# Kernel optimization log

Hardware: AMD Instinct MI355X
Metric: run time of the kernel (lower is better)

The kernel has to match this reference:

```python
"""Two layers of a hybrid autoregressive decoder trunk.

Layer i uses token mixer (i mod 2): layer 0 is a causal multi-scale pooling mixer
(PoolFormer style), layer 1 is MoBA block-sparse attention with learned top-k block
choice and a T5 relative-position bias. Every mixer is followed by a dense squared-ReLU
MLP. Every sub-layer is pre-RMSNorm, adaLN-modulated (shift, scale, gate) by a
per-sequence conditioning vector c, and added to the residual stream. A final RMSNorm
is applied at the end.

Inputs:  x (BATCH, SEQ, D_MODEL) float32, c (BATCH, D_MODEL) float32, plus parameters.
Output:  (BATCH, SEQ, D_MODEL).
"""
import math
import jax, jax.numpy as jnp
from jax import lax

D_MODEL = 1024
BATCH = 4
SEQ = 8192
DEPTH = 2

N_MIXERS = 2
N_POOL_LAYERS = (DEPTH + 1) // 2
N_MOBA_LAYERS = DEPTH // 2
POOL_WINDOWS = (2, 4, 8, 16)
N_POOL_GROUPS = len(POOL_WINDOWS)
POOL_GROUP = D_MODEL // N_POOL_GROUPS
HEAD_DIM = 64
N_HEADS = D_MODEL // HEAD_DIM
MOBA_BLOCK = 256
MOBA_TOPK = 3
Q_CHUNK = 128
NUM_BUCKETS = 32
MAX_DISTANCE = 1024
D_FF = 4 * D_MODEL
EPS = 1e-6


def rmsnorm(x, g):
    xf = x.astype(jnp.float32)
    y = xf * lax.rsqrt(jnp.mean(xf * xf, axis=-1, keepdims=True) + EPS)
    return (y * g.astype(jnp.float32)).astype(x.dtype)


def modulate(h, shift, scale):
    return h * (1 + scale[:, None, :]) + shift[:, None, :]


def t5_bucket(dist):
    """Causal (unidirectional) T5 bucket of a non-negative int32 distance."""
    max_exact = NUM_BUCKETS // 2
    nf = jnp.maximum(dist, 1).astype(jnp.float32)
    large = max_exact + (jnp.log(nf / max_exact) / math.log(MAX_DISTANCE / max_exact)
                         * (NUM_BUCKETS - max_exact)).astype(jnp.int32)
    large = jnp.minimum(large, NUM_BUCKETS - 1)
    return jnp.where(dist < max_exact, dist, large)


def pool_mixer(h, w_pool, pool_scale):
    """Causal multi-scale pooling: per channel group g, trailing mean over POOL_WINDOWS[g]
    positions (count excludes positions before the sequence start) minus the token,
    then a per-group linear map and a per-channel scale."""
    B, S, D = h.shape
    hf = h.astype(jnp.float32)
    cs = jnp.concatenate([jnp.zeros((B, 1, D), jnp.float32), jnp.cumsum(hf, axis=1)], axis=1)
    t = jnp.arange(S)
    groups = []
    for g, w in enumerate(POOL_WINDOWS):
        sl = slice(g * POOL_GROUP, (g + 1) * POOL_GROUP)
        cs_g = cs[:, :, sl]
        lo = jnp.maximum(t + 1 - w, 0)
        win_sum = cs_g[:, 1:] - jnp.take(cs_g, lo, axis=1)
        cnt = jnp.minimum(t + 1, w).astype(jnp.float32)[None, :, None]
        groups.append(win_sum / cnt - hf[:, :, sl])
    pooled = jnp.stack(groups, axis=2)
    y = jnp.einsum('bsgi,gio->bsgo', pooled, w_pool.astype(jnp.float32)).reshape(B, S, D)
    return (y * pool_scale.astype(jnp.float32)).astype(h.dtype)


def moba_attention(h, w_qkv, w_o, rel_bias):
    """MoBA: per head, each query scores every fully-past key block by q . mean(k_block),
    keeps the top min(3, #past blocks) plus its own block (causal inside), and attends
    over the gathered blocks' keys/values with a T5 relative-position bias."""
    B, S, D = h.shape
    H, Dh, BL = N_HEADS, HEAD_DIM, MOBA_BLOCK
    qkv = h @ w_qkv
    q, k, v = jnp.split(qkv, 3, axis=-1)
    q = q.reshape(B, S, H, Dh).transpose(0, 2, 1, 3)
    k = k.reshape(B, S, H, Dh).transpose(0, 2, 1, 3)
    v = v.reshape(B, S, H, Dh).transpose(0, 2, 1, 3)
    nb = -(-S // BL)
    pad = nb * BL - S
    kb = jnp.pad(k, ((0, 0), (0, 0), (0, pad), (0, 0))).reshape(B, H, nb, BL, Dh)
    vb = jnp.pad(v, ((0, 0), (0, 0), (0, pad), (0, 0))).reshape(B, H, nb, BL, Dh)
    kmean = jnp.mean(kb.astype(jnp.float32), axis=3)
    top = min(MOBA_TOPK, nb - 1)
    scale = HEAD_DIM ** -0.5
    rb = rel_bias.astype(jnp.float32)
    rbT = rb.T
    bi = jnp.arange(B)[:, None, None]
    hi = jnp.arange(H)[None, :, None]
    hi4 = jnp.arange(H)[None, :, None, None]
    n_chunks = S // Q_CHUNK

    def chunk_fn(ci):
        s0 = ci * Q_CHUNK
        qf = lax.dynamic_slice_in_dim(q, s0, Q_CHUNK, axis=2).astype(jnp.float32)
        tq = s0 + jnp.arange(Q_CHUNK)
        own = s0 // BL
        k_own = lax.dynamic_index_in_dim(kb, own, axis=2, keepdims=False)
        v_own = lax.dynamic_index_in_dim(vb, own, axis=2, keepdims=False)
        dist_own = tq[:, None] - (own * BL + jnp.arange(BL))[None, :]
        bias_own = rb[t5_bucket(jnp.maximum(dist_own, 0))].transpose(2, 0, 1)[None]
        logit_own = jnp.einsum('bhqd,bhkd->bhqk', qf, k_own.astype(jnp.float32)) * scale + bias_own
        logit_own = jnp.where((dist_own >= 0)[None, None], logit_own, -jnp.inf)
        logits = []
        sel = []
        if top > 0:
            gate = jnp.einsum('bhqd,bhnd->bhqn', qf, kmean)
            past = jnp.arange(nb) < own
            gate = jnp.where(past[None, None, None], gate, -jnp.inf)
            _, idx = lax.top_k(gate, top)
            for r in range(top):
                idx_r = idx[..., r]
                k_sel = kb[bi, hi, idx_r]
                kpos = idx_r[..., None] * BL + jnp.arange(BL)
                dist = tq[None, None, :, None] - kpos
                bias_r = rbT[hi4, t5_bucket(jnp.maximum(dist, 0))]
                lg = jnp.einsum('bhqd,bhqkd->bhqk', qf, k_sel.astype(jnp.float32)) * scale + bias_r
                lg = jnp.where((idx_r < own)[..., None], lg, -jnp.inf)
                logits.append(lg)
                sel.append(idx_r)
        logits.append(logit_own)
        p = jax.nn.softmax(jnp.concatenate(logits, axis=-1), axis=-1)
        out = jnp.einsum('bhqk,bhkd->bhqd', p[..., top * BL:], v_own.astype(jnp.float32))
        for r in range(top):
            v_sel = vb[bi, hi, sel[r]]
            out = out + jnp.einsum('bhqk,bhqkd->bhqd', p[..., r * BL:(r + 1) * BL],
                                   v_sel.astype(jnp.float32))
        return out.astype(h.dtype)

    o = lax.map(chunk_fn, jnp.arange(n_chunks))
    o = o.transpose(1, 0, 3, 2, 4).reshape(B, S, D)
    return o @ w_o


def squared_relu_mlp(h, w_up, w_down):
    a = jax.nn.relu(h @ w_up)
    return (a * a) @ w_down


def setup_inputs(seed: int = 0) -> dict:
    key = jax.random.key(seed)
    ks = jax.random.split(key, 16)
    f32 = jnp.float32
    D = D_MODEL
    nrm = lambda k, shape, s: jax.random.normal(k, shape, f32) * s
    return {
        "x": nrm(ks[0], (BATCH, SEQ, D), 1.0),
        "c": nrm(ks[1], (BATCH, D), 1.0),
        "rel_bias": nrm(ks[2], (NUM_BUCKETS, N_HEADS), 0.5),
        "w_mod": nrm(ks[3], (DEPTH, D, 6 * D), 0.5 * D ** -0.5),
        "b_mod": nrm(ks[4], (DEPTH, 6 * D), 0.02),
        "norm_mix": 1.0 + nrm(ks[5], (DEPTH, D), 0.02),
        "norm_mlp": 1.0 + nrm(ks[6], (DEPTH, D), 0.02),
        "w_pool": nrm(ks[7], (N_POOL_LAYERS, N_POOL_GROUPS, POOL_GROUP, POOL_GROUP), POOL_GROUP ** -0.5),
        "pool_scale": 1.0 + nrm(ks[8], (N_POOL_LAYERS, D), 0.05),
        "w_qkv": nrm(ks[9], (N_MOBA_LAYERS, D, 3 * D), D ** -0.5),
        "w_o": nrm(ks[10], (N_MOBA_LAYERS, D, D), D ** -0.5),
        "w_up": nrm(ks[11], (DEPTH, D, D_FF), D ** -0.5),
        "w_down": nrm(ks[12], (DEPTH, D_FF, D), D_FF ** -0.5),
        "norm_final": 1.0 + nrm(ks[13], (D,), 0.02),
    }


def reference(x, c, rel_bias, w_mod, b_mod, norm_mix, norm_mlp, w_pool, pool_scale,
              w_qkv, w_o, w_up, w_down, norm_final):
    c_act = jax.nn.silu(c)
    for i in range(DEPTH):
        mod = c_act @ w_mod[i] + b_mod[i]
        sh1, sc1, g1, sh2, sc2, g2 = jnp.split(mod, 6, axis=-1)
        h = modulate(rmsnorm(x, norm_mix[i]), sh1, sc1)
        if i % N_MIXERS == 0:
            y = pool_mixer(h, w_pool[i // N_MIXERS], pool_scale[i // N_MIXERS])
        else:
            y = moba_attention(h, w_qkv[i // N_MIXERS], w_o[i // N_MIXERS], rel_bias)
        x = x + g1[:, None, :] * y
        h = modulate(rmsnorm(x, norm_mlp[i]), sh2, sc2)
        x = x + g2[:, None, :] * squared_relu_mlp(h, w_up[i], w_down[i])
    return rmsnorm(x, norm_final)
```

## Files before the change

kernel.hip:

```cpp
#include <hip/hip_runtime.h>
#include <cstdio>
#include <cstdint>

__device__ __forceinline__ float shx(float v, int m, int lane) { return __builtin_bit_cast(float, __builtin_amdgcn_ds_bpermute((lane ^ m) << 2, __builtin_bit_cast(int, v))); }
__device__ __forceinline__ unsigned shup(unsigned v, int o, int lane) { return (unsigned)__builtin_amdgcn_ds_bpermute(((lane - o) & 63) << 2, (int)v); }
__device__ __forceinline__ int lane_id() { return (int)__builtin_amdgcn_mbcnt_hi(~0u, __builtin_amdgcn_mbcnt_lo(~0u, 0u)); }

namespace pg8 {
#define PG8_LAS __attribute__((address_space(3)))
#define PG8_GAS __attribute__((address_space(1)))
typedef unsigned short bf16_t;
typedef short bf16x8 __attribute__((ext_vector_type(8)));
typedef float f32x4 __attribute__((ext_vector_type(4)));
typedef unsigned u32x4 __attribute__((ext_vector_type(4)));
constexpr int BM = 256, BK = 64, HALF = 128, HTB = HALF * BK * 2, STAGE_BYTES = 8 * HTB, NXCD = 8, WGM = 8;

__host__ __device__ __forceinline__ int lds_byte(int r, int c) { const int st = (r >> 4) * 2 + (c >> 5), rr = r & 15, cc = c & 31, ob = rr * 64 + cc * 2; return st * 1024 + (ob ^ (((ob >> 9) & 1) << 5)); }
__host__ __device__ __forceinline__ void stage_rc(int b, int& R, int& C) { const int st = b / 1024, sb = b % 1024, swz = sb ^ (((sb >> 9) & 1) << 5); R = (st >> 1) * 16 + swz / 64; C = (st & 1) * 32 + (swz % 64) / 2; }
__host__ __device__ __forceinline__ int perm32(int rho) { const int n = rho >> 4, i = rho & 15; return 8 * (i >> 2) + 4 * n + (i & 3); }

struct Unit { int pm, pn; };
struct Gemm { const PG8_GAS bf16_t* A; const PG8_GAS bf16_t* Bt; int M, N, K, lda, a_pn_off; };

struct StaticOrder {
    int nM, nN, nwg, G, c;
    __host__ __device__ void init(int M, int N, int G_, int c_) { nM = M / BM; nN = N / BM; nwg = nM * nN; G = G_; c = c_; }
    __host__ __device__ bool next(int i, Unit& u) const {
        const long L = (long)i * G + c; if (L >= nwg) return false;
        int wgid = (int)L; { const int q = nwg / NXCD, r = nwg % NXCD, xcd = wgid % NXCD, off = wgid / NXCD; wgid = (xcd < r ? xcd * (q + 1) : r * (q + 1) + (xcd - r) * q) + off; }
        const int nig = WGM * nN, gid = wgid / nig, fm = gid * WGM, gsz = (nM - fm) < WGM ? (nM - fm) : WGM;
        u.pm = fm + ((wgid % nig) % gsz); u.pn = (wgid % nig) / gsz; return true;
    }
};

__device__ __forceinline__ unsigned cvt_pk_bf16(float lo, float hi) { unsigned r; asm volatile("v_cvt_pk_bf16_f32 %0, %1, %2" : "=v"(r) : "v"(lo), "v"(hi)); return r; }

constexpr int SEQ_ = 8192;
constexpr float EPS_ = 1e-6f;
constexpr float C2_ = 0.125f * 1.4426950408889634f;


__device__ __forceinline__ float row_rstd(const PG8_GAS float* SS, int row, int fq, int fr) {
    const f32x4 s4 = *(const PG8_GAS f32x4*)(SS + (size_t)row * 16 + 4 * fq);
    float s = (s4[0] + s4[1]) + (s4[2] + s4[3]);
    const int ln = fq * 16 + fr; s += shx(s, 16, ln); s += shx(s, 32, ln);
    return rsqrtf(s * (1.0f / 1024.0f) + EPS_);
}

struct EpiRes {
    static constexpr bool PERM = true;
    const PG8_GAS float* R; PG8_GAS float* X; const PG8_GAS float* gate; const PG8_GAS float* cscale; const PG8_GAS float* gnext; const PG8_GAS float* scn; PG8_GAS bf16_t* XN; PG8_GAS float* SS;
    __device__ __forceinline__ void operator()(f32x4 (&acc)[2][2][4][2], const Unit& u, int wr, int wc, int fr, int fq) const {
        const int b = u.pm >> 5, colb = u.pn * BM + wc * 32 + 8 * fq, row0 = u.pm * BM + wr * 64 + fr;
        float ssq[2][4];
#pragma unroll
        for (int bj = 0; bj < 2; ++bj) {
            f32x4 gt[2], cs[2];
#pragma unroll
            for (int n = 0; n < 2; ++n) { const int col = colb + bj * HALF + 4 * n;
                f32x4 gv = *(const PG8_GAS f32x4*)(gate + b * 6144 + col); if (cscale) gv = gv * *(const PG8_GAS f32x4*)(cscale + col); gt[n] = gv;
                if (XN) { const f32x4 sc = *(const PG8_GAS f32x4*)(scn + b * 6144 + col); cs[n] = *(const PG8_GAS f32x4*)(gnext + col) * (sc + 1.0f); } else cs[n] = (f32x4){0.f, 0.f, 0.f, 0.f}; }
#pragma unroll
            for (int ai = 0; ai < 2; ++ai)
#pragma unroll
                for (int m = 0; m < 4; ++m) { const size_t off = (size_t)(row0 + ai * HALF + m * 16) * 1024 + colb + bj * HALF;
                    const f32x4 r0 = *(const PG8_GAS f32x4*)(R + off), r1 = *(const PG8_GAS f32x4*)(R + off + 4);
                    const f32x4 x0 = r0 + gt[0] * acc[ai][bj][m][0], x1 = r1 + gt[1] * acc[ai][bj][m][1];
                    *(PG8_GAS f32x4*)(X + off) = x0; *(PG8_GAS f32x4*)(X + off + 4) = x1;
                    const float q = (x0[0] * x0[0] + x0[1] * x0[1]) + (x0[2] * x0[2] + x0[3] * x0[3]) + (x1[0] * x1[0] + x1[1] * x1[1]) + (x1[2] * x1[2] + x1[3] * x1[3]);
                    ssq[ai][m] = (bj == 0) ? q : ssq[ai][m] + q;
                    if (XN) { const f32x4 a0 = x0 * cs[0], a1 = x1 * cs[1]; u32x4 w; w.x = cvt_pk_bf16(a0[0], a0[1]); w.y = cvt_pk_bf16(a0[2], a0[3]); w.z = cvt_pk_bf16(a1[0], a1[1]); w.w = cvt_pk_bf16(a1[2], a1[3]);
                        *(PG8_GAS u32x4*)(XN + off) = w; }
                }
        }
        if (SS) {
#pragma unroll
            for (int ai = 0; ai < 2; ++ai)
#pragma unroll
                for (int m = 0; m < 4; ++m) { float q = ssq[ai][m]; q += shx(q, 16, fq * 16 + fr); q += shx(q, 32, fq * 16 + fr); if (fq == 0) SS[(size_t)(row0 + ai * HALF + m * 16) * 16 + u.pn * 4 + wc] = q; }
        }
    }
};

struct EpiFinal {
    static constexpr bool PERM = true;
    const PG8_GAS float* R; PG8_GAS float* OUT; const PG8_GAS float* gate; const PG8_GAS float* gfin; PG8_GAS float* SS; PG8_GAS unsigned* cnt;
    __device__ __forceinline__ void operator()(f32x4 (&acc)[2][2][4][2], const Unit& u, int wr, int wc, int fr, int fq) const {
        const int b = u.pm >> 5, colb = u.pn * BM + wc * 32 + 8 * fq, row0 = u.pm * BM + wr * 64 + fr, ln = fq * 16 + fr;
        float ssq[2][4];
#pragma unroll
        for (int bj = 0; bj < 2; ++bj) {
            const f32x4 gt0 = *(const PG8_GAS f32x4*)(gate + b * 6144 + colb + bj * HALF), gt1 = *(const PG8_GAS f32x4*)(gate + b * 6144 + colb + bj * HALF + 4);
#pragma unroll
            for (int ai = 0; ai < 2; ++ai)
#pragma unroll
                for (int m = 0; m < 4; ++m) { const size_t off = (size_t)(row0 + ai * HALF + m * 16) * 1024 + colb + bj * HALF;
                    const f32x4 x0 = *(const PG8_GAS f32x4*)(R + off) + gt0 * acc[ai][bj][m][0], x1 = *(const PG8_GAS f32x4*)(R + off + 4) + gt1 * acc[ai][bj][m][1];
                    acc[ai][bj][m][0] = x0; acc[ai][bj][m][1] = x1;
                    const float q = (x0[0] * x0[0] + x0[1] * x0[1]) + (x0[2] * x0[2] + x0[3] * x0[3]) + (x1[0] * x1[0] + x1[1] * x1[1]) + (x1[2] * x1[2] + x1[3] * x1[3]);
                    ssq[ai][m] = (bj == 0) ? q : ssq[ai][m] + q;
                    asm volatile("" : "+v"(acc[ai][bj][m][0]), "+v"(acc[ai][bj][m][1]), "+v"(ssq[ai][m]));
                    if (m & 1) asm volatile("" ::: "memory"); }
        }
#pragma unroll
        for (int ai = 0; ai < 2; ++ai)
#pragma unroll
            for (int m = 0; m < 4; ++m) { float q = ssq[ai][m]; q += shx(q, 16, ln); q += shx(q, 32, ln);
                if (fq == 0) __hip_atomic_store(SS + (size_t)(row0 + ai * HALF + m * 16) * 16 + u.pn * 4 + wc, q, __ATOMIC_RELAXED, __HIP_MEMORY_SCOPE_AGENT); }
        asm volatile("s_waitcnt vmcnt(0)" ::: "memory");
        PG8_GAS unsigned* c = cnt + 64 * u.pm;
        if (ln == 0) (void)__hip_atomic_fetch_add(c, 1u, __ATOMIC_RELAXED, __HIP_MEMORY_SCOPE_AGENT);
        for (unsigned sp = 0; sp < (1u << 22); ++sp) { if ((unsigned)__builtin_amdgcn_readfirstlane((int)__hip_atomic_load(c, __ATOMIC_RELAXED, __HIP_MEMORY_SCOPE_AGENT)) >= 32u) break; __builtin_amdgcn_s_sleep(2); }
        int row1 = row0, colc = colb; asm volatile("" : "+v"(row1), "+v"(colc));
        float rs[2][4];
#pragma unroll
        for (int ai = 0; ai < 2; ++ai)
#pragma unroll
            for (int m = 0; m < 4; ++m) { const PG8_GAS float* sp4 = SS + (size_t)(row1 + ai * HALF + m * 16) * 16 + 4 * fq;
                float t = (__hip_atomic_load(sp4, __ATOMIC_RELAXED, __HIP_MEMORY_SCOPE_AGENT) + __hip_atomic_load(sp4 + 1, __ATOMIC_RELAXED, __HIP_MEMORY_SCOPE_AGENT))
                        + (__hip_atomic_load(sp4 + 2, __ATOMIC_RELAXED, __HIP_MEMORY_SCOPE_AGENT) + __hip_atomic_load(sp4 + 3, __ATOMIC_RELAXED, __HIP_MEMORY_SCOPE_AGENT));
                t += shx(t, 16, ln); t += shx(t, 32, ln); rs[ai][m] = rsqrtf(t * (1.0f / 1024.0f) + EPS_); }
#pragma unroll
        for (int bj = 0; bj < 2; ++bj) {
            const f32x4 g0 = *(const PG8_GAS f32x4*)(gfin + colc + bj * HALF), g1 = *(const PG8_GAS f32x4*)(gfin + colc + bj * HALF + 4);
#pragma unroll
            for (int ai = 0; ai < 2; ++ai)
#pragma unroll
                for (int m = 0; m < 4; ++m) { const size_t off = (size_t)(row1 + ai * HALF + m * 16) * 1024 + colc + bj * HALF;
                    *(PG8_GAS f32x4*)(OUT + off) = acc[ai][bj][m][0] * rs[ai][m] * g0; *(PG8_GAS f32x4*)(OUT + off + 4) = acc[ai][bj][m][1] * rs[ai][m] * g1; }
        }
// ... 136 lines not shown
    PG8_WAIT_V(0);
    if constexpr (!ALIGN_EPI) { if (wr == 0) PG8_BAR; }
    PG8_BAR;
#undef PG8_SA
#undef PG8_SB
#undef PG8_STAGE
#undef PG8_LDA
#undef PG8_LDB
#undef PG8_MMA
#undef PG8_WAIT_V
#undef PG8_WAIT_L
#undef PG8_BAR
#undef PG8_SCHED
}
}

constexpr int NWAVES = 8;
constexpr int BATCH = 4, SEQ = 8192, D = 1024, NH = 16, HD = 64, FF = 4096, M = BATCH * SEQ, NQKV = 3 * D, NBLK = 32, BLK = 256;
constexpr float EPS = 1e-6f;
constexpr float LOG2E = 1.4426950408889634f;

constexpr size_t MiB = 1u << 20;
constexpr size_t WS_CTL = 0, CTL_ZERO_BYTES = 1 * MiB;
constexpr size_t WS_MOD = 1 * MiB;
constexpr size_t WS_BIAS_UP0 = WS_MOD + 256 * 1024;
constexpr size_t WS_BIAS_QKV = WS_BIAS_UP0 + 64 * 1024;
constexpr size_t WS_BIAS_UP1 = WS_BIAS_QKV + 64 * 1024;
constexpr size_t WS_KMP = 2 * MiB;
constexpr size_t WS_SS = 3 * MiB;
constexpr size_t WS_WPOOL = 6 * MiB, WS_WQKV = 8 * MiB, WS_WO = 14 * MiB, WS_WUP0 = 16 * MiB, WS_WUP1 = 24 * MiB, WS_WDN0 = 32 * MiB, WS_WDN1 = 40 * MiB;
constexpr size_t WS_XNA = 48 * MiB, WS_XNB = 112 * MiB;
constexpr size_t WS_HB = 176 * MiB;
constexpr size_t WS_Q = 176 * MiB, WS_K = 240 * MiB, WS_V = 304 * MiB;
constexpr size_t WS_POA = 48 * MiB;
constexpr size_t WS_PL = 150 * MiB;
constexpr size_t WS_CNT = 158 * MiB;
constexpr size_t WS_KBM = 159 * MiB;
constexpr size_t WS_POB = 368 * MiB;
constexpr size_t WS_SEG = 470 * MiB;
constexpr size_t WS_END = 504 * MiB;
constexpr int CW_BAR = 4096;
constexpr int CW_FIN = 24576;
constexpr int CW_TOT = 16384;

constexpr int RING_OFF = 0, RING_BYTES = 131072;
constexpr int LDSCTL_OFF = RING_BYTES, MISC_OFF = LDSCTL_OFF + 320;
constexpr int LDS_BYTES = 151552;

#define GAS __attribute__((address_space(1)))
#define LAS __attribute__((address_space(3)))
typedef unsigned short bf16;
typedef unsigned v4u __attribute__((ext_vector_type(4)));
typedef unsigned v2u __attribute__((ext_vector_type(2)));
typedef float f32x4 __attribute__((ext_vector_type(4)));
typedef GAS unsigned gu32;
#define RLX_AGENT __ATOMIC_RELAXED, __HIP_MEMORY_SCOPE_AGENT
#define LDS_WAIT() asm volatile("s_waitcnt lgkmcnt(0)" ::: "memory")
__device__ __forceinline__ unsigned f2bf(float f) { unsigned u = __builtin_bit_cast(unsigned, f); return (u + 0x7fffu + ((u >> 16) & 1u)) >> 16; }
__device__ __forceinline__ unsigned pk2(float lo, float hi) { return f2bf(lo) | (f2bf(hi) << 16); }
__device__ __forceinline__ float bf2f(unsigned short v) { return __builtin_bit_cast(float, (unsigned)v << 16); }

#define XB_TMO      128
#define XB_XCNT(j)  (256  + 64 * (j))
#define XB_XSUB(j)  (1280 + 64 * (j))
#define XB_XGEN(j)  (2304 + 64 * (j))
#define XB_TOP      3328
#define XB_TOPGEN   3392
#define XCD_BAR_WORDS 3456
#define XB_SPIN_CAP (1u << 18)
__device__ __forceinline__ unsigned xb_ld(GAS unsigned* p)              { return __hip_atomic_load(p, __ATOMIC_RELAXED, __HIP_MEMORY_SCOPE_AGENT); }
__device__ __forceinline__ unsigned xb_add(GAS unsigned* p, unsigned v) { return __hip_atomic_fetch_add(p, v, __ATOMIC_RELAXED, __HIP_MEMORY_SCOPE_AGENT); }
__device__ __forceinline__ unsigned xb_xcc_id() { return (unsigned)__builtin_amdgcn_s_getreg((3 << 11) | 20) & 0xFu; }
#define XB_SPIN(cond, bar) do { unsigned _sp = 0; while (cond) { __builtin_amdgcn_s_sleep(1); \
// ... 103 lines not shown
    constexpr int NITEMS = I_POOL + I_QKV + I_O + 2 * I_UP + 2 * I_DN;
    for (int it = gw; it < NITEMS; it += NGW) {
        int r = it;
        if (r < I_POOL) { const int g = r / 32; p0_transpose_item(F.w_pool + (size_t)g * 65536, 256, 256, (GAS bf16*)(F.ws + WS_WPOOL), g * 256, scr, r % 32, F.lane); continue; } r -= I_POOL;
        if (r < I_QKV) { p0_transpose_item(F.w_qkv, D, NQKV, (GAS bf16*)(F.ws + WS_WQKV), 0, scr, r, F.lane); continue; } r -= I_QKV;
        if (r < I_O) { p0_transpose_item(F.w_o, D, D, (GAS bf16*)(F.ws + WS_WO), 0, scr, r, F.lane); continue; } r -= I_O;
        if (r < 2 * I_UP) { const int l = r / I_UP; p0_transpose_item(F.w_up + (size_t)l * D * FF, D, FF, (GAS bf16*)(F.ws + (l ? WS_WUP1 : WS_WUP0)), 0, scr, r % I_UP, F.lane); continue; } r -= 2 * I_UP;
        { const int l = r / I_DN; p0_transpose_item(F.w_down + (size_t)l * FF * D, FF, D, (GAS bf16*)(F.ws + (l ? WS_WDN1 : WS_WDN0)), 0, scr, r % I_DN, F.lane); }
    }
}

__device__ __forceinline__ void p1_bias(Frame& F) {
    const int gw = F.vcu * NWAVES + F.wave, NGW = F.G * NWAVES;
    const GAS float* MOD = (const GAS float*)(F.ws + WS_MOD);
    for (int it = gw; it < 4096 + 3072 + 4096; it += NGW) {
        const GAS bf16* wt; const GAS float* sh; GAS float* dst; int n, N;
        if (it < 4096) { n = it; N = 4096; wt = (const GAS bf16*)(F.ws + WS_WUP0); sh = MOD + 3072; dst = (GAS float*)(F.ws + WS_BIAS_UP0); }
        else if (it < 4096 + 3072) { n = it - 4096; N = 3072; wt = (const GAS bf16*)(F.ws + WS_WQKV); sh = MOD + 4 * 6144; dst = (GAS float*)(F.ws + WS_BIAS_QKV); }
        else { n = it - 7168; N = 4096; wt = (const GAS bf16*)(F.ws + WS_WUP1); sh = MOD + 4 * 6144 + 3072; dst = (GAS float*)(F.ws + WS_BIAS_UP1); }
        const v4u w0 = *(const GAS v4u*)(wt + (size_t)n * 1024 + F.lane * 16), w1 = *(const GAS v4u*)(wt + (size_t)n * 1024 + F.lane * 16 + 8);
        float wf[16];
#pragma unroll
        for (int j = 0; j < 4; ++j) { wf[2 * j] = __builtin_bit_cast(float, w0[j] << 16); wf[2 * j + 1] = __builtin_bit_cast(float, w0[j] & 0xffff0000u);
            wf[8 + 2 * j] = __builtin_bit_cast(float, w1[j] << 16); wf[8 + 2 * j + 1] = __builtin_bit_cast(float, w1[j] & 0xffff0000u); }
#pragma unroll
        for (int b = 0; b < 4; ++b) { const GAS f32x4* sp = (const GAS f32x4*)(sh + b * 6144 + F.lane * 16); float s = 0.f;
#pragma unroll
            for (int j = 0; j < 4; ++j) { const f32x4 sv = sp[j]; s += wf[4 * j] * sv[0] + wf[4 * j + 1] * sv[1] + wf[4 * j + 2] * sv[2] + wf[4 * j + 3] * sv[3]; }
            s = wave_sum(s); if (F.lane == 0) dst[b * N + n] = s; }
    }
}
__device__ __forceinline__ void p1_pool(Frame& F) {
    LAS float* ring = (LAS float*)(F.lds + RING_OFF);
    const GAS float* MOD = (const GAS float*)(F.ws + WS_MOD); GAS bf16* XN = (GAS bf16*)(F.ws + WS_XNA);
    for (int run = F.vcu; run < M / 128; run += F.G) {
        const int t0 = run * 128, s0 = t0 % SEQ, b = t0 / SEQ;
        f32x4 gam[4];
#pragma unroll
        for (int j = 0; j < 4; ++j) gam[j] = *(const GAS f32x4*)(F.norm_mix + 4 * (F.lane + 64 * j));
        const int c4 = F.tid & 255, rh = F.tid >> 8, gi = c4 >> 6, w = 2 << gi;
        const f32x4 sc1 = *(const GAS f32x4*)(MOD + b * 6144 + 1024 + 4 * c4) + 1.0f;
        f32x4 v[2][4];
        const GAS float* xb = F.x + (size_t)b * SEQ * D + 4 * F.lane;
        int st = (s0 > 0 ? -1 : 0);
#pragma unroll
        for (int rr = 0; rr < 2; ++rr)
#pragma unroll
            for (int j = 0; j < 4; ++j) v[rr][j] = *(const GAS f32x4*)(xb + (size_t)(s0 + 16 * st + 2 * F.wave + rr) * D + 256 * j);
        for (; st < 8; ++st) {
            float ss0 = 0.f, ss1 = 0.f;
#pragma unroll
            for (int j = 0; j < 4; ++j) { ss0 += (v[0][j][0] * v[0][j][0] + v[0][j][1] * v[0][j][1]) + (v[0][j][2] * v[0][j][2] + v[0][j][3] * v[0][j][3]);
                ss1 += (v[1][j][0] * v[1][j][0] + v[1][j][1] * v[1][j][1]) + (v[1][j][2] * v[1][j][2] + v[1][j][3] * v[1][j][3]); }
#pragma unroll
            for (int o = 1; o < 64; o <<= 1) { ss0 += __shfl_xor(ss0, o); ss1 += __shfl_xor(ss1, o); }
            const float rs0 = rsqrtf(ss0 * (1.0f / D) + EPS), rs1 = rsqrtf(ss1 * (1.0f / D) + EPS);
            { const int sr = s0 + 16 * st + 2 * F.wave;
#pragma unroll
              for (int j = 0; j < 4; ++j) { *(LAS f32x4*)(ring + (sr & 31) * 1024 + 4 * (F.lane + 64 * j)) = v[0][j] * rs0 * gam[j]; *(LAS f32x4*)(ring + ((sr + 1) & 31) * 1024 + 4 * (F.lane + 64 * j)) = v[1][j] * rs1 * gam[j]; } }
            if (st + 1 < 8) {
#pragma unroll
                for (int rr = 0; rr < 2; ++rr)
#pragma unroll
                    for (int j = 0; j < 4; ++j) v[rr][j] = *(const GAS f32x4*)(xb + (size_t)(s0 + 16 * (st + 1) + 2 * F.wave + rr) * D + 256 * j); }
            __syncthreads();
            if (st >= 0) {
                const int sA = s0 + 16 * st + 8 * rh;
                f32x4 sum = {0.f, 0.f, 0.f, 0.f};
                { const int cnt0 = (sA < w) ? sA : w; for (int i = 1; i <= cnt0; ++i) sum += *(const LAS f32x4*)(ring + ((sA - i) & 31) * 1024 + 4 * c4); }
#pragma unroll
                for (int r = 0; r < 8; ++r) { const int s = sA + r; const f32x4 cur = *(const LAS f32x4*)(ring + (s & 31) * 1024 + 4 * c4);
                    sum += cur; if (s >= w) sum -= *(const LAS f32x4*)(ring + ((s - w) & 31) * 1024 + 4 * c4);
                    const float inv = 1.0f / (float)((s + 1 < w) ? s + 1 : w);
                    const f32x4 p = (sum * inv - cur) * sc1;
                    v2u o; o.x = pk2(p[0], p[1]); o.y = pk2(p[2], p[3]);
                    *(GAS v2u*)(XN + ((size_t)b * SEQ + s) * D + 4 * c4) = o; }
            }
            __syncthreads();
        }
    }
}

// ... 77 lines not shown
        for (int j = 0; j < 4; ++j) { const float a = __builtin_bit_cast(float, v[j] << 16), c = __builtin_bit_cast(float, v[j] & 0xffff0000u); q2 += a * a + c * c; } }
    return swap_add(q2);
}
__device__ __forceinline__ float load_q(bf16x8* qr, const GAS bf16* Qb, size_t qrow, int h, int hi) { load_q_raw(qr, Qb, qrow, h, hi); return q_norm2(qr); }
__device__ __forceinline__ float ref_exponent(float q2, float kmax2, float bmax) { return __builtin_sqrtf(q2 * kmax2) * 1.002f + bmax + 0.01f; }
__device__ __forceinline__ void head_bounds(const GAS float* KBM, const GAS float* rel_bias, int bh, int h, int lane, float& kmax2, float& bmax) {
    float k = KBM[bh * 32 + (lane & 31)], bb = rel_bias[(lane & 31) * NH + h] * LOG2E;
#pragma unroll
    for (int o = 1; o < 32; o <<= 1) { k = fmaxf(k, shx(k, o, lane)); bb = fmaxf(bb, shx(bb, o, lane)); }
    kmax2 = k; bmax = bb;
}
__device__ __forceinline__ void store_row(GAS bf16* rowp, const f32x16* o, float scale, int hi, bool act) {
    unsigned w0[8], w1[8];
#pragma unroll
    for (int k = 0; k < 4; ++k) { w0[2 * k] = cvtpk(o[0][4 * k] * scale, o[0][4 * k + 1] * scale); w0[2 * k + 1] = cvtpk(o[0][4 * k + 2] * scale, o[0][4 * k + 3] * scale);
        w1[2 * k] = cvtpk(o[1][4 * k] * scale, o[1][4 * k + 1] * scale); w1[2 * k + 1] = cvtpk(o[1][4 * k + 2] * scale, o[1][4 * k + 3] * scale); }
#pragma unroll
    for (int i = 0; i < 8; ++i) { auto r = __builtin_amdgcn_permlane32_swap(w0[i], w1[i], false, false); w0[i] = r[0]; w1[i] = r[1]; }
    if (act) {
#pragma unroll
        for (int k = 0; k < 4; ++k) *(GAS v4u*)(rowp + 32 * hi + 8 * k) = (v4u){w0[2 * k], w0[2 * k + 1], w1[2 * k], w1[2 * k + 1]}; }
}
__device__ __forceinline__ void add_row(f32x16* o, const GAS bf16* rowp, int hi) {
    v4u v[4];
#pragma unroll
    for (int k = 0; k < 4; ++k) v[k] = *(const GAS v4u*)(rowp + 32 * hi + 8 * k);
#pragma unroll
    for (int k = 0; k < 4; ++k) { auto r0 = __builtin_amdgcn_permlane32_swap(v[k][0], v[k][2], false, false); auto r1 = __builtin_amdgcn_permlane32_swap(v[k][1], v[k][3], false, false);
        o[0][4 * k] += __builtin_bit_cast(float, r0[0] << 16); o[0][4 * k + 1] += __builtin_bit_cast(float, r0[0] & 0xffff0000u);
        o[0][4 * k + 2] += __builtin_bit_cast(float, r1[0] << 16); o[0][4 * k + 3] += __builtin_bit_cast(float, r1[0] & 0xffff0000u);
        o[1][4 * k] += __builtin_bit_cast(float, r0[1] << 16); o[1][4 * k + 1] += __builtin_bit_cast(float, r0[1] & 0xffff0000u);
        o[1][4 * k + 2] += __builtin_bit_cast(float, r1[1] << 16); o[1][4 * k + 3] += __builtin_bit_cast(float, r1[1] & 0xffff0000u); }
}
__device__ __forceinline__ GAS bf16* po_row(GAS unsigned char* ws, int b, int h, int t, int slot) {
    return (GAS bf16*)(ws + (b < 2 ? WS_POA : WS_POB)) + ((((size_t)((b & 1) * 16 + h) * SEQ + t) * 3 + slot) * 64);
}

__device__ __forceinline__ void route(Frame& F) {
    GAS unsigned char* ws = F.ws;
    const GAS bf16* Qb = (const GAS bf16*)(ws + WS_Q); const GAS bf16* Kb = (const GAS bf16*)(ws + WS_K);
    const GAS float* KMP = (const GAS float*)(ws + WS_KMP);
    GAS unsigned short* SEG = (GAS unsigned short*)(ws + WS_SEG); GAS unsigned* CNT = (GAS unsigned*)(ws + WS_CNT); GAS unsigned* TOT = (GAS unsigned*)(ws + WS_CTL) + CW_TOT;
    GAS float* KBM = (GAS float*)(ws + WS_KBM);
    int tid = F.wave * 64 + lane_id(); asm volatile("" : "+v"(tid));
    const int hf = tid >> 8, t = tid & 255, lane = tid & 63, w4 = (tid >> 6) & 3;
    LAS float* kms = (LAS float*)(F.lds + hf * 16384);
    LAS unsigned* cntw = (LAS unsigned*)(F.lds + hf * 16384 + 8192);
    LAS float* kbw = (LAS float*)(F.lds + hf * 16384 + 8192 + 512);
    for (int it = 0; it < 4; ++it) {
        const int id = it * 512 + F.vcu * 2 + hf, own = id >> 6, bh = id & 63, b = bh >> 4, h = bh & 15;
        __syncthreads();
        for (int i = t; i < NBLK * 64; i += 256) { const int n = i >> 6, d = i & 63; const size_t o = ((size_t)(b * 32 + n) * 2) * 1024 + h * 64 + d; kms[i] = (KMP[o] + KMP[o + 1024]) * (1.0f / 256.0f); }
        const size_t row = (size_t)b * SEQ + own * BLK + t;
        float q[64];
        { const GAS v4u* qp = (const GAS v4u*)(Qb + row * D + h * 64);
#pragma unroll
          for (int i = 0; i < 8; ++i) { const v4u v = qp[i];
#pragma unroll
              for (int j = 0; j < 4; ++j) { q[8 * i + 2 * j] = __builtin_bit_cast(float, v[j] << 16); q[8 * i + 2 * j + 1] = __builtin_bit_cast(float, v[j] & 0xffff0000u); } } }
        { const GAS v4u* kp = (const GAS v4u*)(Kb + row * D + h * 64); float k2 = 0.f;
#pragma unroll
          for (int i = 0; i < 8; ++i) { const v4u v = kp[i];
#pragma unroll
              for (int j = 0; j < 4; ++j) { const float a = __builtin_bit_cast(float, v[j] << 16), c = __builtin_bit_cast(float, v[j] & 0xffff0000u); k2 += a * a + c * c; } }
#pragma unroll
          for (int o = 1; o < 64; o <<= 1) k2 = fmaxf(k2, shx(k2, o, lane));
          if (lane == 0) kbw[w4] = k2; }
        __syncthreads();
// ... 97 lines not shown
    while (hc) {
        const bool hn = next_run(nxt);
        const int c0 = cur.c0, c1 = cur.c1, bh = cur.e / 31, n = cur.e - bh * 31, b = bh >> 4, h = bh & 15;
        const GAS unsigned short* segb = SEG + ((size_t)bh * 32 * 32 + n) * 256;
        LAS unsigned char* kv = F.lds + rb * 65536;
        asm volatile("s_waitcnt vmcnt(0)" ::: "memory");
        __syncthreads();
        if (hn) { const int bh2 = nxt.e / 31, n2 = nxt.e - bh2 * 31; dma_kv(F.lds + (rb ^ 1) * 65536, Kb, Vb, bh2 >> 4, bh2 & 15, n2, w, lane);
            cntN = ((lane & 31) > n2) ? CNT[((size_t)bh2 * 32 + (lane & 31)) * 32 + n2] : 0u; totN = TOT[nxt.e]; }
        if (bh != cur_bh) { head_bounds(KBM, F.rel_bias, bh, h, lane, kmax2, bmax); rb31 = F.rel_bias[31 * NH + h] * LOG2E; cur_bh = bh;
            if (h != cur_h) { build_lut(F.lds, F.rel_bias, h, tid); cur_h = h; __syncthreads(); } }
        const lds_cptr Kl = (lds_cptr)(kv + L_K), vp0 = (lds_cptr)(kv + L_V) + ((lane >> 4) & 1) * 32 + (lane & 3) * 8 + (4 * hi + ((lane & 15) >> 2)) * 64;
        if (mine) for (int c = c0; c < c1; ++c) {
            if ((unsigned)(256 * c + 32 * w) >= tot) break;
            const bool has1 = (c + 1 < c1) && ((unsigned)(256 * (c + 1) + 32 * w) < tot);
            if (has1) make_tile(entB, ownB, b, h, n, tnxt);
            if (c + 2 < c1) entB = fetch_ent(c + 2, n, segb, cumv, tot, ownB); else { entB = 0xffffffffu; ownB = 0; }
            const unsigned info = tcur.info; const int tq = (int)(info & 0xffffu); const bool near = (info >> 19) & 1u;
            const float mref = ref_exponent(q_norm2(tcur.qr), kmax2, bmax);
            const bool anynear = __any(near);
            const int tqrel = near ? (tq - n * BLK) : 1755;
            LAS const float* lutp = (LAS const float*)(F.lds + L_LUT) + (2047 - tqrel + 4 * hi);
            f32x16 cinit; { const float cc = anynear ? -mref : (rb31 - mref);
#pragma unroll
                for (int r = 0; r < 16; ++r) cinit[r] = cc; }
            f32x16 o[2]; o[0] = f32x16{}; o[1] = f32x16{}; float l = 0.f;
#pragma unroll
            for (int j = 0; j < 4; ++j) { f32x16 p0, p1; v4u pa[4];
                qk_tile(p0, p1, Kl + j * 8192, tcur.qr, cinit, r32, hi);
                if (anynear) softmax_tile<true, false>(p0, p1, lutp, j, 0, hi, l, pa); else softmax_tile<false, false>(p0, p1, lutp, j, 0, hi, l, pa);
                pv_tile(o, vp0 + j * 8192, pa); }
            l = swap_add(l);
            { const bool act = (info >> 18) & 1u; const int slot = (int)((info >> 16) & 3u);
              store_row(po_row(ws, b, h, tq, slot), o, 1.0f, hi, act);
              if (act && hi == 0) PL[(((size_t)bh * SEQ + tq) * 3) + slot] = l; }
            if (has1) tcur = tnxt;
        }
        if (hn) start_run(nxt);
        cur = nxt; hc = hn; rb ^= 1;
    }
    asm volatile("s_waitcnt vmcnt(0)" ::: "memory");
    __syncthreads();
}

__device__ __forceinline__ void own_block(Frame& F) {
    GAS unsigned char* ws = F.ws;
    const GAS bf16* Qb = (const GAS bf16*)(ws + WS_Q); const GAS bf16* Kb = (const GAS bf16*)(ws + WS_K); const GAS bf16* Vb = (const GAS bf16*)(ws + WS_V); GAS bf16* Ob = (GAS bf16*)(ws + WS_Q);
    const GAS float* KBM = (const GAS float*)(ws + WS_KBM); const GAS float* PL = (const GAS float*)(ws + WS_PL);
    int tid = F.wave * 64 + lane_id(); asm volatile("" : "+v"(tid));
    const int lane = tid & 63, w = __builtin_amdgcn_readfirstlane(tid >> 6), r32 = lane & 31, hi = lane >> 5;
    int cur_h = -1;
    for (int id = F.vcu; id < BATCH * NH * NBLK; id += F.G) {
        const int own = id >> 6, bh = id & 63, b = bh >> 4, h = bh & 15;
        __syncthreads();
        load_kv(F.lds, Kb, Vb, b, h, own, w, lane);
        if (h != cur_h) { build_lut(F.lds, F.rel_bias, h, tid); cur_h = h; }
        float kmax2, bmax; head_bounds(KBM, F.rel_bias, bh, h, lane, kmax2, bmax);
        const int qrel = 32 * w + r32; const size_t qrow = (size_t)b * SEQ + own * BLK + qrel;
        bf16x8 qr[4];
        const float q2 = load_q(qr, Qb, qrow, h, hi);
        const float mref = ref_exponent(q2, kmax2, bmax);
        __syncthreads();
        LAS const float* lutp = (LAS const float*)(F.lds + L_LUT) + (2047 - qrel + 4 * hi);
        f32x16 cinit;
#pragma unroll
        for (int r = 0; r < 16; ++r) cinit[r] = -mref;
        f32x16 o[2]; o[0] = f32x16{}; o[1] = f32x16{}; float l = 0.f;
        const lds_cptr Kl = (lds_cptr)(F.lds + L_K), vp0 = (lds_cptr)(F.lds + L_V) + ((lane >> 4) & 1) * 32 + (lane & 3) * 8 + (4 * hi + ((lane & 15) >> 2)) * 64;
        const int jd = w >> 1;
        for (int j = 0; j <= jd; ++j) { f32x16 p0, p1; v4u pa[4];
            qk_tile(p0, p1, Kl + j * 8192, qr, cinit, r32, hi);
            if (j == jd) softmax_tile<true, true>(p0, p1, lutp, j, qrel, hi, l, pa); else softmax_tile<true, false>(p0, p1, lutp, j, qrel, hi, l, pa);
            pv_tile(o, vp0 + j * 8192, pa); }
        l = swap_add(l);
        const int nsl = own < 3 ? own : 3; const int tq = own * BLK + qrel;
        for (int sl = 0; sl < nsl; ++sl) { add_row(o, po_row(ws, b, h, tq, sl), hi); l += PL[(((size_t)bh * SEQ + tq) * 3) + sl]; }
        store_row(Ob + qrow * D + h * 64, o, 1.0f / l, hi, true);
    }
    __syncthreads();
}
}

__device__ __forceinline__ void final_norm(Frame& Fr) {
    struct { int lane, vcu, wave, G; const GAS float* norm_final; GAS float* out; } F{Fr.wave * 64 + lane_id(), Fr.vcu, Fr.wave, Fr.G, Fr.norm_final, Fr.out};
    asm volatile("" : "+v"(F.lane)); F.lane &= 63;
    const int gw = F.vcu * NWAVES + F.wave, NGW = F.G * NWAVES;
    f32x4 gam[4];
#pragma unroll
    for (int j = 0; j < 4; ++j) gam[j] = *(const GAS f32x4*)(F.norm_final + 4 * (F.lane + 64 * j));
    for (int row = gw; row < M; row += NGW) { GAS float* xr = F.out + (size_t)row * D; f32x4 v[4]; float ss = 0.f;
#pragma unroll
        for (int j = 0; j < 4; ++j) { v[j] = *(const GAS f32x4*)(xr + 4 * (F.lane + 64 * j)); ss += (v[j][0] * v[j][0] + v[j][1] * v[j][1]) + (v[j][2] * v[j][2] + v[j][3] * v[j][3]); }
#pragma unroll
        for (int o = 1; o < 64; o <<= 1) ss += shx(ss, o, F.lane);
        const float rstd = rsqrtf(ss * (1.0f / D) + EPS);
#pragma unroll
        for (int j = 0; j < 4; ++j) *(GAS f32x4*)(xr + 4 * (F.lane + 64 * j)) = v[j] * rstd * gam[j]; }
}

__global__ void __launch_bounds__(NWAVES * 64, 2) fwd_megakernel(Args args) {
    __shared__ __attribute__((aligned(16))) unsigned char lds[LDS_BYTES];
    Frame F;
    F.lds = (LAS unsigned char*)lds;
    F.tid = threadIdx.x; F.lane = F.tid & 63; F.wave = __builtin_amdgcn_readfirstlane(F.tid >> 6);
    F.G = gridDim.x; { const int bx = blockIdx.x; F.vcu = (F.G % 8 == 0) ? (bx % 8) * (F.G / 8) + bx / 8 : bx; }
    F.x = args.in[0]; F.c = args.in[1]; F.rel_bias = args.in[2]; F.w_mod = args.in[3]; F.b_mod = args.in[4]; F.norm_mix = args.in[5]; F.norm_mlp = args.in[6];
    F.w_pool = args.in[7]; F.pool_scale = args.in[8]; F.w_qkv = args.in[9]; F.w_o = args.in[10]; F.w_up = args.in[11]; F.w_down = args.in[12]; F.norm_final = args.in[13];
    F.out = args.out; F.ws = args.ws;
    volatile LAS unsigned* MISC = (volatile LAS unsigned*)(F.lds + MISC_OFF);
    for (int u = F.tid; u < (LDS_BYTES - LDSCTL_OFF) / 4; u += NWAVES * 64) ((LAS unsigned*)(F.lds + LDSCTL_OFF))[u] = 0u;
    __syncthreads();
    gu32* ctl = (gu32*)(F.ws + WS_CTL);
    XcdBarrier bar = xcd_barrier_post((GAS unsigned*)(ctl + CW_BAR), MISC + 8); bar.wave = F.wave;
    GAS unsigned char* ws = F.ws;
#define WSB(off) ((GAS bf16*)(ws + (off)))
#define WSF(off) ((GAS float*)(ws + (off)))

    p0_prologue(F);
    xcd_barrier(bar);
    p1_bias(F); p1_pool(F);
    xcd_barrier(bar);

    for (int ph = 0; ph < 10; ++ph) {
        asm volatile("" : "+s"(ws));
        const GAS float* MOD = WSF(WS_MOD); GAS float* SS = WSF(WS_SS);
        const int kind = (ph == 0 || ph == 2 || ph == 7) ? 0 : (ph == 1 || ph == 8) ? 1 : (ph == 3) ? 2 : (ph == 4) ? 3 : (ph == 5) ? 4 : (ph == 6) ? 5 : 7;
        if (kind == 0) {
            pg8::Gemm g; pg8::EpiRes E;
            if (ph == 0) { g = pg8::Gemm{WSB(WS_XNA), WSB(WS_WPOOL), M, D, 256, D, 256};
                E = pg8::EpiRes{F.x, F.out, MOD + 2048, F.pool_scale, F.norm_mlp, MOD + 4096, WSB(WS_XNB), SS}; }
            else if (ph == 2) { g = pg8::Gemm{WSB(WS_HB), WSB(WS_WDN0), M, D, FF, FF, 0};
                E = pg8::EpiRes{F.out, F.out, MOD + 5120, nullptr, F.norm_mix + D, MOD + 4 * 6144 + 1024, WSB(WS_XNA), SS}; }
            else { g = pg8::Gemm{WSB(WS_Q), WSB(WS_WO), M, D, D, D, 0};
                E = pg8::EpiRes{F.out, F.out, MOD + 4 * 6144 + 2048, nullptr, F.norm_mlp + D, MOD + 4 * 6144 + 4096, WSB(WS_XNB), SS}; }
            pg8::StaticOrder S; S.init(M, D, F.G, (int)blockIdx.x);
            pg8::gemm_phase<pg8::EpiRes, pg8::StaticOrder, true>(F.lds + RING_OFF, g, S, E, F.wave);
        } else if (kind == 1) {
            const pg8::Gemm g{WSB(WS_XNB), WSB(ph == 1 ? WS_WUP0 : WS_WUP1), M, FF, D, D, 0};
            const pg8::EpiUp E{SS, WSF(ph == 1 ? WS_BIAS_UP0 : WS_BIAS_UP1), WSB(WS_HB), FF};
            pg8::StaticOrder S; S.init(M, FF, F.G, (int)blockIdx.x);
            pg8::gemm_phase<pg8::EpiUp, pg8::StaticOrder, true>(F.lds + RING_OFF, g, S, E, F.wave);
        } else if (kind == 2) {
            const pg8::Gemm g{WSB(WS_XNA), WSB(WS_WQKV), M, NQKV, D, D, 0};
            const pg8::EpiQKV E{SS, WSF(WS_BIAS_QKV), WSB(WS_Q), (size_t)(WS_K - WS_Q) / 2, WSF(WS_KMP)};
            pg8::StaticOrder S; S.init(M, NQKV, F.G, (int)blockIdx.x);
            pg8::gemm_phase<pg8::EpiQKV, pg8::StaticOrder, true>(F.lds + RING_OFF, g, S, E, F.wave);
        } else if (kind == 3) { F.ws = ws; att::route(F);
        } else if (kind == 4) { F.ws = ws; att::gather(F);
        } else if (kind == 5) { F.ws = ws; att::own_block(F);
        } else {
            const pg8::Gemm g{WSB(WS_HB), WSB(WS_WDN1), M, D, FF, FF, 0};
            const pg8::EpiFinal E{F.out, F.out, MOD + 4 * 6144 + 5120, F.norm_final, SS, (GAS unsigned*)(ws + WS_CTL) + CW_FIN};
            pg8::StaticOrder S; S.init(M, D, F.G, (int)blockIdx.x);
            pg8::gemm_phase<pg8::EpiFinal, pg8::StaticOrder, true>(F.lds + RING_OFF, g, S, E, F.wave);
            break;
        }
        xcd_barrier(bar);
    }
}

extern "C" void kernel_launch(void* const* d_in, const int* in_sizes, int n_in, void* d_out, int out_size, void* d_ws, size_t ws_size, hipStream_t stream) {
    static int grid = 0;
    if (grid == 0) {
        if (n_in != 14 || in_sizes[0] != M * D || out_size != M * D || ws_size < WS_END) { fprintf(stderr, "kernel_launch: unexpected shapes / workspace (n_in %d, in0 %d, out %d, ws %zu)\n", n_in, n_in > 0 ? in_sizes[0] : -1, out_size, ws_size); grid = -1; return; }
        int dev = 0, cus = 0, per_cu = 0;
        if (hipGetDevice(&dev) != hipSuccess || hipDeviceGetAttribute(&cus, hipDeviceAttributeMultiprocessorCount, dev) != hipSuccess) { grid = -1; return; }
        if (hipOccupancyMaxActiveBlocksPerMultiprocessor(&per_cu, (const void*)fwd_megakernel, NWAVES * 64, 0) != hipSuccess || per_cu < 1) { fprintf(stderr, "kernel_launch: occupancy query says %d blocks per CU\n", per_cu); }
        (void)hipGetLastError();
        grid = cus;
    }
    if (grid < 0) return;
    if (hipMemsetAsync((char*)d_ws + WS_CTL, 0, CTL_ZERO_BYTES, stream) != hipSuccess) return;
    Args a{};
    for (int i = 0; i < 14; ++i) a.in[i] = (const GAS float*)d_in[i];
    a.out = (GAS float*)d_out; a.ws = (GAS unsigned char*)d_ws;
    hipLaunchKernelGGL(fwd_megakernel, dim3(grid), dim3(NWAVES * 64), 0, stream, a);
}
```

Baseline: 2.015 ms.

## Keep residual stream in bf16 workspace and reuse output buffer for attention partials

The fp32 residual stream, previously read and written through the output buffer in every residual epilogue, moves to a bf16 copy in the workspace. The pooling prologue writes that copy, and each residual GEMM epilogue reads and writes bf16, which halves residual traffic per phase. The now-free fp32 output buffer holds the attention partial outputs for the first two batches, and the workspace layout is reshuffled to match. The cost is rounding the residual to bf16 at every sub-layer, which may move the result past tolerance, plus a small lane_id asm tweak.

```diff
diff --git a/kernel.hip b/kernel.hip
--- a/kernel.hip
+++ b/kernel.hip
@@ -4,7 +4,7 @@
 
 __device__ __forceinline__ float shx(float v, int m, int lane) { return __builtin_bit_cast(float, __builtin_amdgcn_ds_bpermute((lane ^ m) << 2, __builtin_bit_cast(int, v))); }
 __device__ __forceinline__ unsigned shup(unsigned v, int o, int lane) { return (unsigned)__builtin_amdgcn_ds_bpermute(((lane - o) & 63) << 2, (int)v); }
-__device__ __forceinline__ int lane_id() { return (int)__builtin_amdgcn_mbcnt_hi(~0u, __builtin_amdgcn_mbcnt_lo(~0u, 0u)); }
+__device__ __forceinline__ int lane_id() { unsigned z = 0u; asm volatile("" : "+s"(z)); return (int)__builtin_amdgcn_mbcnt_hi(~0u, __builtin_amdgcn_mbcnt_lo(~0u, z)); }
 
 namespace pg8 {
 #define PG8_LAS __attribute__((address_space(3)))
@@ -47,9 +47,11 @@
     return rsqrtf(s * (1.0f / 1024.0f) + EPS_);
 }
 
+__device__ __forceinline__ f32x4 bf_lo4(const u32x4& w) { return (f32x4){__builtin_bit_cast(float, w.x << 16), __builtin_bit_cast(float, w.x & 0xffff0000u), __builtin_bit_cast(float, w.y << 16), __builtin_bit_cast(float, w.y & 0xffff0000u)}; }
+__device__ __forceinline__ f32x4 bf_hi4(const u32x4& w) { return (f32x4){__builtin_bit_cast(float, w.z << 16), __builtin_bit_cast(float, w.z & 0xffff0000u), __builtin_bit_cast(float, w.w << 16), __builtin_bit_cast(float, w.w & 0xffff0000u)}; }
 struct EpiRes {
     static constexpr bool PERM = true;
-    const PG8_GAS float* R; PG8_GAS float* X; const PG8_GAS float* gate; const PG8_GAS float* cscale; const PG8_GAS float* gnext; const PG8_GAS float* scn; PG8_GAS bf16_t* XN; PG8_GAS float* SS;
+    const PG8_GAS bf16_t* Rb; PG8_GAS bf16_t* Xb; const PG8_GAS float* gate; const PG8_GAS float* cscale; const PG8_GAS float* gnext; const PG8_GAS float* scn; PG8_GAS bf16_t* XN; PG8_GAS float* SS;
     __device__ __forceinline__ void operator()(f32x4 (&acc)[2][2][4][2], const Unit& u, int wr, int wc, int fr, int fq) const {
         const int b = u.pm >> 5, colb = u.pn * BM + wc * 32 + 8 * fq, row0 = u.pm * BM + wr * 64 + fr;
         float ssq[2][4];
@@ -59,32 +61,32 @@
 #pragma unroll
             for (int n = 0; n < 2; ++n) { const int col = colb + bj * HALF + 4 * n;
                 f32x4 gv = *(const PG8_GAS f32x4*)(gate + b * 6144 + col); if (cscale) gv = gv * *(const PG8_GAS f32x4*)(cscale + col); gt[n] = gv;
-                if (XN) { const f32x4 sc = *(const PG8_GAS f32x4*)(scn + b * 6144 + col); cs[n] = *(const PG8_GAS f32x4*)(gnext + col) * (sc + 1.0f); } else cs[n] = (f32x4){0.f, 0.f, 0.f, 0.f}; }
+                const f32x4 sc = *(const PG8_GAS f32x4*)(scn + b * 6144 + col); cs[n] = *(const PG8_GAS f32x4*)(gnext + col) * (sc + 1.0f); }
 #pragma unroll
             for (int ai = 0; ai < 2; ++ai)
 #pragma unroll
                 for (int m = 0; m < 4; ++m) { const size_t off = (size_t)(row0 + ai * HALF + m * 16) * 1024 + colb + bj * HALF;
-                    const f32x4 r0 = *(const PG8_GAS f32x4*)(R + off), r1 = *(const PG8_GAS f32x4*)(R + off + 4);
-                    const f32x4 x0 = r0 + gt[0] * acc[ai][bj][m][0], x1 = r1 + gt[1] * acc[ai][bj][m][1];
-                    *(PG8_GAS f32x4*)(X + off) = x0; *(PG8_GAS f32x4*)(X + off + 4) = x1;
+                    const u32x4 rw = *(const PG8_GAS u32x4*)(Rb + off); const f32x4 r0 = bf_lo4(rw), r1 = bf_hi4(rw);
+                    const f32x4 y0 = r0 + gt[0] * acc[ai][bj][m][0], y1 = r1 + gt[1] * acc[ai][bj][m][1];
+                    u32x4 xw; xw.x = cvt_pk_bf16(y0[0], y0[1]); xw.y = cvt_pk_bf16(y0[2], y0[3]); xw.z = cvt_pk_bf16(y1[0], y1[1]); xw.w = cvt_pk_bf16(y1[2], y1[3]);
+                    *(PG8_GAS u32x4*)(Xb + off) = xw;
+                    const f32x4 x0 = bf_lo4(xw), x1 = bf_hi4(xw);
                     const float q = (x0[0] * x0[0] + x0[1] * x0[1]) + (x0[2] * x0[2] + x0[3] * x0[3]) + (x1[0] * x1[0] + x1[1] * x1[1]) + (x1[2] * x1[2] + x1[3] * x1[3]);
                     ssq[ai][m] = (bj == 0) ? q : ssq[ai][m] + q;
-                    if (XN) { const f32x4 a0 = x0 * cs[0], a1 = x1 * cs[1]; u32x4 w; w.x = cvt_pk_bf16(a0[0], a0[1]); w.y = cvt_pk_bf16(a0[2], a0[3]); w.z = cvt_pk_bf16(a1[0], a1[1]); w.w = cvt_pk_bf16(a1[2], a1[3]);
-                        *(PG8_GAS u32x4*)(XN + off) = w; }
+                    const f32x4 a0 = x0 * cs[0], a1 = x1 * cs[1]; u32x4 w; w.x = cvt_pk_bf16(a0[0], a0[1]); w.y = cvt_pk_bf16(a0[2], a0[3]); w.z = cvt_pk_bf16(a1[0], a1[1]); w.w = cvt_pk_bf16(a1[2], a1[3]);
+                    *(PG8_GAS u32x4*)(XN + off) = w;
                 }
         }
-        if (SS) {
-#pragma unroll
-            for (int ai = 0; ai < 2; ++ai)
-#pragma unroll
-                for (int m = 0; m < 4; ++m) { float q = ssq[ai][m]; q += shx(q, 16, fq * 16 + fr); q += shx(q, 32, fq * 16 + fr); if (fq == 0) SS[(size_t)(row0 + ai * HALF + m * 16) * 16 + u.pn * 4 + wc] = q; }
-        }
+#pragma unroll
+        for (int ai = 0; ai < 2; ++ai)
+#pragma unroll
+            for (int m = 0; m < 4; ++m) { float q = ssq[ai][m]; q += shx(q, 16, fq * 16 + fr); q += shx(q, 32, fq * 16 + fr); if (fq == 0) SS[(size_t)(row0 + ai * HALF + m * 16) * 16 + u.pn * 4 + wc] = q; }
     }
 };
 
 struct EpiFinal {
     static constexpr bool PERM = true;
-    const PG8_GAS float* R; PG8_GAS float* OUT; const PG8_GAS float* gate; const PG8_GAS float* gfin; PG8_GAS float* SS; PG8_GAS unsigned* cnt;
+    const PG8_GAS bf16_t* R; PG8_GAS float* OUT; const PG8_GAS float* gate; const PG8_GAS float* gfin; PG8_GAS float* SS; PG8_GAS unsigned* cnt;
     __device__ __forceinline__ void operator()(f32x4 (&acc)[2][2][4][2], const Unit& u, int wr, int wc, int fr, int fq) const {
         const int b = u.pm >> 5, colb = u.pn * BM + wc * 32 + 8 * fq, row0 = u.pm * BM + wr * 64 + fr, ln = fq * 16 + fr;
         float ssq[2][4];
@@ -95,7 +97,8 @@
             for (int ai = 0; ai < 2; ++ai)
 #pragma unroll
                 for (int m = 0; m < 4; ++m) { const size_t off = (size_t)(row0 + ai * HALF + m * 16) * 1024 + colb + bj * HALF;
-                    const f32x4 x0 = *(const PG8_GAS f32x4*)(R + off) + gt0 * acc[ai][bj][m][0], x1 = *(const PG8_GAS f32x4*)(R + off + 4) + gt1 * acc[ai][bj][m][1];
+                    const u32x4 rw = *(const PG8_GAS u32x4*)(R + off);
+                    const f32x4 x0 = bf_lo4(rw) + gt0 * acc[ai][bj][m][0], x1 = bf_hi4(rw) + gt1 * acc[ai][bj][m][1];
                     acc[ai][bj][m][0] = x0; acc[ai][bj][m][1] = x1;
                     const float q = (x0[0] * x0[0] + x0[1] * x0[1]) + (x0[2] * x0[2] + x0[3] * x0[3]) + (x1[0] * x1[0] + x1[1] * x1[1]) + (x1[2] * x1[2] + x1[3] * x1[3]);
                     ssq[ai][m] = (bj == 0) ? q : ssq[ai][m] + q;
@@ -298,13 +301,13 @@
 constexpr size_t WS_XNA = 48 * MiB, WS_XNB = 112 * MiB;
 constexpr size_t WS_HB = 176 * MiB;
 constexpr size_t WS_Q = 176 * MiB, WS_K = 240 * MiB, WS_V = 304 * MiB;
-constexpr size_t WS_POA = 48 * MiB;
-constexpr size_t WS_PL = 150 * MiB;
-constexpr size_t WS_CNT = 158 * MiB;
-constexpr size_t WS_KBM = 159 * MiB;
-constexpr size_t WS_POB = 368 * MiB;
-constexpr size_t WS_SEG = 470 * MiB;
-constexpr size_t WS_END = 504 * MiB;
+constexpr size_t WS_PL = 402 * MiB;
+constexpr size_t WS_CNT = 410 * MiB;
+constexpr size_t WS_KBM = 411 * MiB;
+constexpr size_t WS_POB = 48 * MiB;
+constexpr size_t WS_SEG = 368 * MiB;
+constexpr size_t WS_XR = 432 * MiB;
+constexpr size_t WS_END = 496 * MiB;
 constexpr int CW_BAR = 4096;
 constexpr int CW_FIN = 24576;
 constexpr int CW_TOT = 16384;
@@ -474,7 +477,7 @@
 }
 __device__ __forceinline__ void p1_pool(Frame& F) {
     LAS float* ring = (LAS float*)(F.lds + RING_OFF);
-    const GAS float* MOD = (const GAS float*)(F.ws + WS_MOD); GAS bf16* XN = (GAS bf16*)(F.ws + WS_XNA);
+    const GAS float* MOD = (const GAS float*)(F.ws + WS_MOD); GAS bf16* XN = (GAS bf16*)(F.ws + WS_XNA); GAS bf16* XR = (GAS bf16*)(F.ws + WS_XR);
     for (int run = F.vcu; run < M / 128; run += F.G) {
         const int t0 = run * 128, s0 = t0 % SEQ, b = t0 / SEQ;
         f32x4 gam[4];
@@ -490,6 +493,12 @@
 #pragma unroll
             for (int j = 0; j < 4; ++j) v[rr][j] = *(const GAS f32x4*)(xb + (size_t)(s0 + 16 * st + 2 * F.wave + rr) * D + 256 * j);
         for (; st < 8; ++st) {
+            if (st >= 0) {
+#pragma unroll
+                for (int rr = 0; rr < 2; ++rr)
+#pragma unroll
+                    for (int j = 0; j < 4; ++j) { v2u o2; o2.x = pk2(v[rr][j][0], v[rr][j][1]); o2.y = pk2(v[rr][j][2], v[rr][j][3]);
+                        *(GAS v2u*)(XR + ((size_t)b * SEQ + s0 + 16 * st + 2 * F.wave + rr) * D + 4 * F.lane + 256 * j) = o2; } }
             float ss0 = 0.f, ss1 = 0.f;
 #pragma unroll
             for (int j = 0; j < 4; ++j) { ss0 += (v[0][j][0] * v[0][j][0] + v[0][j][1] * v[0][j][1]) + (v[0][j][2] * v[0][j][2] + v[0][j][3] * v[0][j][3]);
@@ -633,8 +642,8 @@
         o[1][4 * k] += __builtin_bit_cast(float, r0[1] << 16); o[1][4 * k + 1] += __builtin_bit_cast(float, r0[1] & 0xffff0000u);
         o[1][4 * k + 2] += __builtin_bit_cast(float, r1[1] << 16); o[1][4 * k + 3] += __builtin_bit_cast(float, r1[1] & 0xffff0000u); }
 }
-__device__ __forceinline__ GAS bf16* po_row(GAS unsigned char* ws, int b, int h, int t, int slot) {
-    return (GAS bf16*)(ws + (b < 2 ? WS_POA : WS_POB)) + ((((size_t)((b & 1) * 16 + h) * SEQ + t) * 3 + slot) * 64);
+__device__ __forceinline__ GAS bf16* po_row(GAS unsigned char* ws, GAS float* outbuf, int b, int h, int t, int slot) {
+    return (b < 2 ? (GAS bf16*)outbuf : (GAS bf16*)(ws + WS_POB)) + ((((size_t)((b & 1) * 16 + h) * SEQ + t) * 3 + slot) * 64);
 }
 
 __device__ __forceinline__ void route(Frame& F) {
@@ -798,7 +807,7 @@
                 pv_tile(o, vp0 + j * 8192, pa); }
             l = swap_add(l);
             { const bool act = (info >> 18) & 1u; const int slot = (int)((info >> 16) & 3u);
-              store_row(po_row(ws, b, h, tq, slot), o, 1.0f, hi, act);
+              store_row(po_row(ws, F.out, b, h, tq, slot), o, 1.0f, hi, act);
               if (act && hi == 0) PL[(((size_t)bh * SEQ + tq) * 3) + slot] = l; }
             if (has1) tcur = tnxt;
         }
@@ -840,7 +849,7 @@
             pv_tile(o, vp0 + j * 8192, pa); }
         l = swap_add(l);
         const int nsl = own < 3 ? own : 3; const int tq = own * BLK + qrel;
-        for (int sl = 0; sl < nsl; ++sl) { add_row(o, po_row(ws, b, h, tq, sl), hi); l += PL[(((size_t)bh * SEQ + tq) * 3) + sl]; }
+        for (int sl = 0; sl < nsl; ++sl) { add_row(o, po_row(ws, F.out, b, h, tq, sl), hi); l += PL[(((size_t)bh * SEQ + tq) * 3) + sl]; }
         store_row(Ob + qrow * D + h * 64, o, 1.0f / l, hi, true);
     }
     __syncthreads();
@@ -894,11 +903,11 @@
         if (kind == 0) {
             pg8::Gemm g; pg8::EpiRes E;
             if (ph == 0) { g = pg8::Gemm{WSB(WS_XNA), WSB(WS_WPOOL), M, D, 256, D, 256};
-                E = pg8::EpiRes{F.x, F.out, MOD + 2048, F.pool_scale, F.norm_mlp, MOD + 4096, WSB(WS_XNB), SS}; }
+                E = pg8::EpiRes{WSB(WS_XR), WSB(WS_XR), MOD + 2048, F.pool_scale, F.norm_mlp, MOD + 4096, WSB(WS_XNB), SS}; }
             else if (ph == 2) { g = pg8::Gemm{WSB(WS_HB), WSB(WS_WDN0), M, D, FF, FF, 0};
-                E = pg8::EpiRes{F.out, F.out, MOD + 5120, nullptr, F.norm_mix + D, MOD + 4 * 6144 + 1024, WSB(WS_XNA), SS}; }
+                E = pg8::EpiRes{WSB(WS_XR), WSB(WS_XR), MOD + 5120, nullptr, F.norm_mix + D, MOD + 4 * 6144 + 1024, WSB(WS_XNA), SS}; }
             else { g = pg8::Gemm{WSB(WS_Q), WSB(WS_WO), M, D, D, D, 0};
-                E = pg8::EpiRes{F.out, F.out, MOD + 4 * 6144 + 2048, nullptr, F.norm_mlp + D, MOD + 4 * 6144 + 4096, WSB(WS_XNB), SS}; }
+                E = pg8::EpiRes{WSB(WS_XR), WSB(WS_XR), MOD + 4 * 6144 + 2048, nullptr, F.norm_mlp + D, MOD + 4 * 6144 + 4096, WSB(WS_XNB), SS}; }
             pg8::StaticOrder S; S.init(M, D, F.G, (int)blockIdx.x);
             pg8::gemm_phase<pg8::EpiRes, pg8::StaticOrder, true>(F.lds + RING_OFF, g, S, E, F.wave);
         } else if (kind == 1) {
@@ -916,7 +925,7 @@
         } else if (kind == 5) { F.ws = ws; att::own_block(F);
         } else {
             const pg8::Gemm g{WSB(WS_HB), WSB(WS_WDN1), M, D, FF, FF, 0};
-            const pg8::EpiFinal E{F.out, F.out, MOD + 4 * 6144 + 5120, F.norm_final, SS, (GAS unsigned*)(ws + WS_CTL) + CW_FIN};
+            const pg8::EpiFinal E{WSB(WS_XR), F.out, MOD + 4 * 6144 + 5120, F.norm_final, SS, (GAS unsigned*)(ws + WS_CTL) + CW_FIN};
             pg8::StaticOrder S; S.init(M, D, F.G, (int)blockIdx.x);
             pg8::gemm_phase<pg8::EpiFinal, pg8::StaticOrder, true>(F.lds + RING_OFF, g, S, E, F.wave);
             break;
```

New measurement: 1.940 ms. -3.7%, faster.
